# Kernel optimization log

Hardware: AMD Instinct MI355X
Metric: run time of the kernel (lower is better)

## Reference

```python
import math
import jax, jax.numpy as jnp
from jax import lax

D_MODEL = 4096
BATCH = 4
SEQ = 2048
DEPTH = 1
DEC_BATCH = 128
DEC_SEQ = 8
PAST_LEN = 16384

RET_HEADS = 16
RET_DK = 128
RET_DV = 256
RET_QK = RET_HEADS * RET_DK
RET_V = RET_HEADS * RET_DV
RET_CHUNK = 128
ROPE_BASE = 10000.0

S5_WIDTH = D_MODEL // 2
S5_GROUP = 16
S5_GROUPS = S5_WIDTH // S5_GROUP
S5_STATE = 64

X_HEADS = 4
X_WIDTH = D_MODEL // 2
X_HD = X_WIDTH // X_HEADS
MEM_LEN = 256

DN_ALPHA = (2.0 * DEPTH) ** 0.25
DN_BETA = (8.0 * DEPTH) ** -0.25
LN_EPS = 1e-5
GN_EPS = 1e-5

IN_SPLIT_SIZES = (RET_QK, RET_QK, RET_V, RET_V, S5_WIDTH, S5_WIDTH, X_WIDTH, X_WIDTH, D_MODEL, D_MODEL, D_MODEL)
IN_WIDTH = 2 * RET_QK + 2 * RET_V + 2 * S5_WIDTH + 2 * X_WIDTH + 3 * D_MODEL


F32 = jnp.float32


def _split_points():
    pts, acc = [], 0
    for s in IN_SPLIT_SIZES[:-1]:
        acc += s
        pts.append(acc)
    return pts


def layer_norm(x, g, b):
    xf = x.astype(F32)
    mu = jnp.mean(xf, -1, keepdims=True)
    var = jnp.mean(jnp.square(xf - mu), -1, keepdims=True)
    return ((xf - mu) * lax.rsqrt(var + LN_EPS) * g.astype(F32) + b.astype(F32)).astype(x.dtype)


def head_norm(o):
    of = o.astype(F32)
    mu = jnp.mean(of, -1, keepdims=True)
    var = jnp.mean(jnp.square(of - mu), -1, keepdims=True)
    return ((of - mu) * lax.rsqrt(var + GN_EPS)).astype(o.dtype)


def rotary(x, pos):
    half = RET_DK // 2
    inv = 1.0 / (ROPE_BASE ** (jnp.arange(half, dtype=F32) / half))
    ang = pos.astype(F32)[:, None] * inv[None, :]
    cos = jnp.cos(ang)[None, :, None, :]
    sin = jnp.sin(ang)[None, :, None, :]
    xr = x.astype(F32).reshape(x.shape[:-1] + (half, 2))
    x0, x1 = xr[..., 0], xr[..., 1]
    out = jnp.stack([x0 * cos - x1 * sin, x0 * sin + x1 * cos], -1)
    return out.reshape(x.shape).astype(x.dtype)


def ret_log_decay():
    return jnp.log1p(-jnp.exp2(-5.0 - jnp.arange(RET_HEADS, dtype=F32)))


def retention(q, k, v, s0, chunk):
    B, L = q.shape[0], q.shape[1]
    nc = L // chunk
    lg = ret_log_decay()
    idx = jnp.arange(chunk, dtype=F32)
    rel = idx[:, None] - idx[None, :]
    inner = jnp.where(rel[None] >= 0, jnp.exp(lg[:, None, None] * jnp.maximum(rel, 0.0)[None]), 0.0)
    xi = jnp.exp(lg[:, None] * (idx + 1.0)).T[None, :, :, None]
    zeta = jnp.exp(lg[:, None] * (chunk - 1.0 - idx))
    g_chunk = jnp.exp(lg * chunk)[None, :, None, None]

    def to_chunks(t):
        t = t.astype(F32)
        return t.reshape((B, nc, chunk) + t.shape[2:]).swapaxes(0, 1)

    def step(s, inp):
        qc, kc, vc = inp
        sc = jnp.einsum('bihd,bjhd->bhij', qc, kc) * inner[None]
        o = jnp.einsum('bhij,bjhe->bihe', sc, vc) + jnp.einsum('bihd,bhde->bihe', qc, s) * xi
        s_new = g_chunk * s + jnp.einsum('bjhd,bjhe,hj->bhde', kc, vc, zeta)
        return s_new, o

    s_fin, o = lax.scan(step, s0.astype(F32), (to_chunks(q), to_chunks(k), to_chunks(v)))
    o = o.swapaxes(0, 1).reshape(B, L, RET_HEADS, RET_DV)
    return o.astype(v.dtype), s_fin.astype(s0.dtype)


def s5_discretize(a_re, a_im, log_step, b_re, b_im):
    dt = jnp.exp(log_step.astype(F32))[:, None]
    ar, ai = a_re.astype(F32), a_im.astype(F32)
    mag = jnp.exp(dt * ar)
    abar_re = mag * jnp.cos(dt * ai)
    abar_im = mag * jnp.sin(dt * ai)
    den = ar * ar + ai * ai
    x_re = abar_re - 1.0
    f_re = (x_re * ar + abar_im * ai) / den
    f_im = (abar_im * ar - x_re * ai) / den
    br, bi = b_re.astype(F32), b_im.astype(F32)
    bbar_re = f_re[..., None] * br - f_im[..., None] * bi
    bbar_im = f_re[..., None] * bi + f_im[..., None] * br
    return abar_re, abar_im, bbar_re, bbar_im


def s5_branch(u, h0_re, h0_im, a_re, a_im, log_step, b_re, b_im, c_re, c_im, d_skip):
    B, L = u.shape[0], u.shape[1]
    abar_re, abar_im, bbar_re, bbar_im = s5_discretize(a_re, a_im, log_step, b_re, b_im)
    uf = u.astype(F32)
    ug = uf.reshape(B, L, S5_GROUPS, S5_GROUP)
    bu_re = jnp.einsum('blgp,gnp->blgn', ug, bbar_re)
    bu_im = jnp.einsum('blgp,gnp->blgn', ug, bbar_im)
    h0r, h0i = h0_re.astype(F32), h0_im.astype(F32)
    bu_re = bu_re.at[:, 0].add(abar_re * h0r - abar_im * h0i)
    bu_im = bu_im.at[:, 0].add(abar_re * h0i + abar_im * h0r)
    a_r = jnp.broadcast_to(abar_re, bu_re.shape)
    a_i = jnp.broadcast_to(abar_im, bu_im.shape)

    def combine(e1, e2):
        a1r, a1i, b1r, b1i = e1
        a2r, a2i, b2r, b2i = e2
        return (a1r * a2r - a1i * a2i,
                a1r * a2i + a1i * a2r,
                a2r * b1r - a2i * b1i + b2r,
                a2r * b1i + a2i * b1r + b2i)

    _, _, h_re, h_im = lax.associative_scan(combine, (a_r, a_i, bu_re, bu_im), axis=1)
    y = (jnp.einsum('blgn,gpn->blgp', h_re, c_re.astype(F32))
         - jnp.einsum('blgn,gpn->blgp', h_im, c_im.astype(F32)))
    y = y.reshape(B, L, S5_WIDTH) + d_skip.astype(F32) * uf
    return y.astype(u.dtype), h_re[:, -1].astype(h0_re.dtype), h_im[:, -1].astype(h0_im.dtype)


def cross_attend(q, mk, mv):
    s = jnp.einsum('blhd,bmhd->bhlm', q, mk).astype(F32) * (X_HD ** -0.5)
    p = jax.nn.softmax(s, axis=-1).astype(mv.dtype)
    return jnp.einsum('bhlm,bmhd->blhd', p, mv)


def memory_kv(mem, w_mem_kv):
    B = mem.shape[0]
    kv = mem @ w_mem_kv
    mk, mv = jnp.split(kv, 2, axis=-1)
    return mk.reshape(B, MEM_LEN, X_HEADS, X_HD), mv.reshape(B, MEM_LEN, X_HEADS, X_HD)


def mixer_layer(x, pos, s_ret, h_re, h_im, mem_k, mem_v, chunk,
                w_in, a_re, a_im, log_step, b_re, b_im, c_re, c_im, d_skip, w_glu,
                w_proj_a, w_proj_b, w_proj_c, w_out, ln_g, ln_b):
    B, L = x.shape[0], x.shape[1]
    z = x @ w_in
    q, k, v, g_ret, u, g_s5, qx, g_x, m_a, m_b, m_c = jnp.split(z, _split_points(), axis=-1)

    q = rotary(q.reshape(B, L, RET_HEADS, RET_DK), pos)
    k = rotary(k.reshape(B, L, RET_HEADS, RET_DK), pos) * (RET_DK ** -0.5)
    v = v.reshape(B, L, RET_HEADS, RET_DV)
    o_ret, s_ret_new = retention(q, k, v, s_ret, chunk)
    o_ret = head_norm(o_ret).reshape(B, L, RET_V) * jax.nn.silu(g_ret)

    y_s5, h_re_new, h_im_new = s5_branch(u, h_re, h_im, a_re, a_im, log_step, b_re, b_im, c_re, c_im, d_skip)
    gl = jax.nn.gelu(y_s5)
    glu_a, glu_b = jnp.split(gl @ w_glu, 2, axis=-1)
    o_s5 = glu_a * jax.nn.sigmoid(glu_b) * jax.nn.silu(g_s5)

    o_x = cross_attend(qx.reshape(B, L, X_HEADS, X_HD), mem_k, mem_v).reshape(B, L, X_WIDTH) * jax.nn.silu(g_x)

    merged = (jax.nn.sigmoid(m_a) * (o_ret @ w_proj_a)
              + jax.nn.sigmoid(m_b) * (o_s5 @ w_proj_b)
              + jax.nn.sigmoid(m_c) * (o_x @ w_proj_c))
    out = merged @ w_out
    x_new = layer_norm(DN_ALPHA * x + out, ln_g, ln_b)
    return x_new, s_ret_new, h_re_new, h_im_new


def setup_inputs(seed: int = 0) -> dict:
    key = jax.random.key(seed)
    ks = jax.random.split(key, 32)
    nrm = jax.random.normal
    Dp = DEPTH
    inp = {}
    inp["x_prompt"] = nrm(ks[0], (BATCH, SEQ, D_MODEL), F32)
    inp["x_sample"] = nrm(ks[1], (DEC_BATCH, DEC_SEQ, D_MODEL), F32)
    inp["mem_prompt"] = nrm(ks[2], (BATCH, MEM_LEN, D_MODEL), F32)
    inp["state_ret"] = nrm(ks[3], (Dp, DEC_BATCH, RET_HEADS, RET_DK, RET_DV), F32)
    inp["state_s5_re"] = 0.1 * nrm(ks[4], (Dp, DEC_BATCH, S5_GROUPS, S5_STATE), F32)
    inp["state_s5_im"] = 0.1 * nrm(ks[5], (Dp, DEC_BATCH, S5_GROUPS, S5_STATE), F32)
    inp["cache_mem_k"] = nrm(ks[6], (Dp, DEC_BATCH, MEM_LEN, X_HEADS, X_HD), F32)
    inp["cache_mem_v"] = nrm(ks[7], (Dp, DEC_BATCH, MEM_LEN, X_HEADS, X_HD), F32)
    inp["w_in"] = nrm(ks[8], (Dp, D_MODEL, IN_WIDTH), F32) * (D_MODEL ** -0.5)
    inp["w_mem_kv"] = nrm(ks[9], (Dp, D_MODEL, 2 * X_WIDTH), F32) * (D_MODEL ** -0.5)
    inp["s5_a_re"] = -0.5 + 0.01 * nrm(ks[10], (Dp, S5_GROUPS, S5_STATE), F32)
    inp["s5_a_im"] = (jnp.pi * jnp.arange(S5_STATE, dtype=F32))[None, None, :] + 0.01 * nrm(ks[11], (Dp, S5_GROUPS, S5_STATE), F32)
    inp["s5_log_step"] = jax.random.uniform(ks[12], (Dp, S5_GROUPS), F32, minval=math.log(1e-3), maxval=math.log(1e-1))
    inp["s5_b_re"] = nrm(ks[13], (Dp, S5_GROUPS, S5_STATE, S5_GROUP), F32) * ((2.0 * S5_GROUP) ** -0.5)
    inp["s5_b_im"] = nrm(ks[14], (Dp, S5_GROUPS, S5_STATE, S5_GROUP), F32) * ((2.0 * S5_GROUP) ** -0.5)
    inp["s5_c_re"] = nrm(ks[15], (Dp, S5_GROUPS, S5_GROUP, S5_STATE), F32) * ((2.0 * S5_STATE) ** -0.5)
    inp["s5_c_im"] = nrm(ks[16], (Dp, S5_GROUPS, S5_GROUP, S5_STATE), F32) * ((2.0 * S5_STATE) ** -0.5)
    inp["s5_d"] = nrm(ks[17], (Dp, S5_WIDTH), F32)
    inp["w_glu"] = nrm(ks[18], (Dp, S5_WIDTH, 2 * S5_WIDTH), F32) * (S5_WIDTH ** -0.5)
    inp["w_proj_a"] = nrm(ks[19], (Dp, RET_V, D_MODEL), F32) * (RET_V ** -0.5) * DN_BETA
    inp["w_proj_b"] = nrm(ks[20], (Dp, S5_WIDTH, D_MODEL), F32) * (S5_WIDTH ** -0.5) * DN_BETA
    inp["w_proj_c"] = nrm(ks[21], (Dp, X_WIDTH, D_MODEL), F32) * (X_WIDTH ** -0.5) * DN_BETA
    inp["w_out"] = nrm(ks[22], (Dp, D_MODEL, D_MODEL), F32) * (D_MODEL ** -0.5) * DN_BETA
    inp["ln_g"] = 1.0 + 0.01 * nrm(ks[23], (Dp, D_MODEL), F32)
    inp["ln_b"] = 0.01 * nrm(ks[24], (Dp, D_MODEL), F32)
    return inp


def reference(x_prompt, x_sample, mem_prompt, state_ret, state_s5_re, state_s5_im, cache_mem_k, cache_mem_v,
              w_in, w_mem_kv, s5_a_re, s5_a_im, s5_log_step, s5_b_re, s5_b_im, s5_c_re, s5_c_im, s5_d, w_glu,
              w_proj_a, w_proj_b, w_proj_c, w_out, ln_g, ln_b):
    pos_p = jnp.arange(SEQ, dtype=jnp.int32)
    pos_s = PAST_LEN + jnp.arange(DEC_SEQ, dtype=jnp.int32)
    chunk_p = min(RET_CHUNK, SEQ)
    yp, ys = x_prompt, x_sample
    ret_p, hre_p, him_p, mk_p_all, mv_p_all = [], [], [], [], []
    ret_s, hre_s, him_s = [], [], []
    for l in range(DEPTH):
        lw = (w_in[l], s5_a_re[l], s5_a_im[l], s5_log_step[l], s5_b_re[l], s5_b_im[l], s5_c_re[l], s5_c_im[l],
              s5_d[l], w_glu[l], w_proj_a[l], w_proj_b[l], w_proj_c[l], w_out[l], ln_g[l], ln_b[l])
        mk_p, mv_p = memory_kv(mem_prompt, w_mem_kv[l])
        s0 = jnp.zeros((BATCH, RET_HEADS, RET_DK, RET_DV), x_prompt.dtype)
# ... rest of the reference not shown
```

## Files before the change

### kernel.hip

```cpp
#include <hip/hip_runtime.h>
#include <cstdio>
#include <cstdint>
#include <cmath>

#ifndef REP_P0
#define REP_P0 1
#endif
#ifndef REP_P1
#define REP_P1 1
#endif
#ifndef REP_P2
#define REP_P2 1
#endif
#ifndef REP_RP
#define REP_RP REP_P2
#endif
#ifndef REP_XP
#define REP_XP REP_P2
#endif
#ifndef REP_SP
#define REP_SP REP_P2
#endif
#ifndef REP_SS
#define REP_SS REP_P2
// ... 498 lines not shown
                for (int bj = 0; bj < 2; ++bj) { const u32x2 c = gc[(ai * 4 + m) * 2 + bj]; f32x4 o0, o1;
#pragma unroll
                    for (int j = 0; j < 4; ++j) { o0[j] = acc[ai][bj][m][0][j] * ub(c.x, j); o1[j] = acc[ai][bj][m][1][j] * ub(c.y, j); }
                    *(u32x2*)(merged + (size_t)row * LD8 + col0 + bj * 32) = pk8_fp8(o0, o1, 16.f / 255.f); } }
    }
};
struct EpiOut {
    static constexpr bool PERM = true, WIDE = true, MID = false, AFTER_DRAIN = false; static constexpr int MID_T1 = -1, MID_T2 = -1;
    __device__ __forceinline__ void pre(f32x4 (&)[2][2][4][2], const Unit&, int, int, int, int, int) const {}
    const bf16_t* xbf; bf16_t* vb;
    __device__ __forceinline__ void mid(f32x4 (&)[2][2][4][2], const Unit&, int, int, int, int, int) const {}
    __device__ __forceinline__ void operator()(const f32x4 (&acc)[2][2][4][2], const Unit& u, int wr, int wc, int fr, int fq) const {
        const int row0 = u.pm * 256 + wr * 64 + fr, col0 = u.pn * 256 + wc * 64 + 8 * fq;
        u32x4 xw16[16];
#pragma unroll
        for (int ai = 0; ai < 2; ++ai)
#pragma unroll
            for (int m = 0; m < 4; ++m) { const bf16_t* xr = xbf + (size_t)(row0 + ai * 128 + m * 16) * LDX + col0;
#pragma unroll
                for (int bj = 0; bj < 2; ++bj) xw16[(ai * 4 + m) * 2 + bj] = *(const u32x4*)(xr + bj * 32); }
#pragma unroll
        for (int ai = 0; ai < 2; ++ai)
#pragma unroll
            for (int m = 0; m < 4; ++m) { const int row = row0 + ai * 128 + m * 16;
#pragma unroll
                for (int bj = 0; bj < 2; ++bj) { const u32x4 xw = xw16[(ai * 4 + m) * 2 + bj];
                    const f32x4 x0 = {__uint_as_float(xw.x << 16), __uint_as_float(xw.x & 0xffff0000u), __uint_as_float(xw.y << 16), __uint_as_float(xw.y & 0xffff0000u)}, x1 = {__uint_as_float(xw.z << 16), __uint_as_float(xw.z & 0xffff0000u), __uint_as_float(xw.w << 16), __uint_as_float(xw.w & 0xffff0000u)};
                    const f32x4 v0 = x0 * DN_ALPHA + acc[ai][bj][m][0], v1 = x1 * DN_ALPHA + acc[ai][bj][m][1];
                    u32x4 w; w.x = cvt_pk_bf16(v0[0], v0[1]); w.y = cvt_pk_bf16(v0[2], v0[3]); w.z = cvt_pk_bf16(v1[0], v1[1]); w.w = cvt_pk_bf16(v1[2], v1[3]);
                    *(u32x4*)(vb + (size_t)row * ALD + col0 + bj * 32) = w; } }
    }
    __device__ __forceinline__ void quarter(const f32x4 (&q)[2][2][2], const Unit& u, int wr, int wc, int fr, int fq, int ai, int mh) const {
        const int row0 = u.pm * 256 + wr * 64 + fr + ai * 128 + mh * 32, col0 = u.pn * 256 + wc * 64 + 8 * fq;
#pragma unroll
        for (int mm = 0; mm < 2; ++mm) { const int row = row0 + mm * 16; const bf16_t* xr = xbf + (size_t)row * LDX + col0;
#pragma unroll
            for (int bj = 0; bj < 2; ++bj) { const u32x4 xw = *(const u32x4*)(xr + bj * 32);
                    const f32x4 x0 = {__uint_as_float(xw.x << 16), __uint_as_float(xw.x & 0xffff0000u), __uint_as_float(xw.y << 16), __uint_as_float(xw.y & 0xffff0000u)}, x1 = {__uint_as_float(xw.z << 16), __uint_as_float(xw.z & 0xffff0000u), __uint_as_float(xw.w << 16), __uint_as_float(xw.w & 0xffff0000u)};
                const f32x4 v0 = x0 * DN_ALPHA + q[bj][mm][0], v1 = x1 * DN_ALPHA + q[bj][mm][1];
                u32x4 w; w.x = cvt_pk_bf16(v0[0], v0[1]); w.y = cvt_pk_bf16(v0[2], v0[3]); w.z = cvt_pk_bf16(v1[0], v1[1]); w.w = cvt_pk_bf16(v1[2], v1[3]);
                *(u32x4*)(vb + (size_t)row * ALD + col0 + bj * 32) = w; } }
    }
};
struct EpiProjQ {
    static constexpr bool PERM = true, WIDE = true, MID = false, AFTER_DRAIN = false; static constexpr int MID_T1 = -1, MID_T2 = -1;
    const unsigned char* zm8; unsigned char* merged;
    __device__ __forceinline__ void mid(f32x4 (&)[2][2][4][2], const Unit&, int, int, int, int, int) const {}
    __device__ __forceinline__ void pre(f32x4 (&acc)[2][2][4][2], const Unit& u, int wr, int wc, int fr, int fq, int kq) const {
        const int row0 = u.pm * 256 + wr * 64 + fr, col0 = u.pn * 256 + wc * 64 + 8 * fq;
        const unsigned char* zb = zm8 + (size_t)row0 * LDM8 + col0 + (kq < 2 ? 0 : kq - 1) * 4096;
        u32x2 gpre[16];
#pragma unroll
        for (int i = 0; i < 16; ++i) gpre[i] = *(const u32x2*)(zb + (size_t)((i >> 3) * 128 + ((i >> 1) & 3) * 16) * LDM8 + (i & 1) * 32);
#pragma unroll
        for (int ai = 0; ai < 2; ++ai)
#pragma unroll
            for (int m = 0; m < 4; ++m) {
#pragma unroll
                for (int bj = 0; bj < 2; ++bj) { const u32x2 c = gpre[(ai * 4 + m) * 2 + bj];
#pragma unroll
                    for (int n = 0; n < 2; ++n) {
#pragma unroll
                        for (int j = 0; j < 4; ++j) acc[ai][bj][m][n][j] *= ub(c[n], j) * (1.f / 255.f);
                        asm volatile("" : "+v"(acc[ai][bj][m][n])); } } }
    }
    __device__ __forceinline__ void operator()(const f32x4 (&acc)[2][2][4][2], const Unit& u, int wr, int wc, int fr, int fq) const {
        const int row0 = u.pm * 256 + wr * 64 + fr, col0 = u.pn * 256 + wc * 64 + 8 * fq;
#pragma unroll
        for (int ai = 0; ai < 2; ++ai)
#pragma unroll
            for (int m = 0; m < 4; ++m) { const int row = row0 + ai * 128 + m * 16;
#pragma unroll
                for (int bj = 0; bj < 2; ++bj) *(u32x2*)(merged + (size_t)row * LD8 + col0 + bj * 32) = pk8_fp8(acc[ai][bj][m][0], acc[ai][bj][m][1], 16.f); }
    }
    __device__ __forceinline__ void quarter(const f32x4 (&q)[2][2][2], const Unit& u, int wr, int wc, int fr, int fq, int ai, int mh) const {
        const int row0 = u.pm * 256 + wr * 64 + fr + ai * 128 + mh * 32, col0 = u.pn * 256 + wc * 64 + 8 * fq;
#pragma unroll
        for (int mm = 0; mm < 2; ++mm) { const int row = row0 + mm * 16;
#pragma unroll
            for (int bj = 0; bj < 2; ++bj) *(u32x2*)(merged + (size_t)row * LD8 + col0 + bj * 32) = pk8_fp8(q[bj][mm][0], q[bj][mm][1], 16.f); }
    }
};
constexpr int SLAB_BYTES = 262144;
template <class Inner, int NS = 4, bool DEFER = false> struct EpiSplit {
    static constexpr bool PERM = Inner::PERM, WIDE = Inner::WIDE, MID = false, AFTER_DRAIN = true; static constexpr int MID_T1 = -1, MID_T2 = -1;
    static constexpr bool BF = true; static constexpr int SLB = BF ? SLAB_BYTES / 2 : SLAB_BYTES;
    Inner inner; unsigned char* slab; unsigned* ticket; int kq;
    __device__ __forceinline__ void mid(f32x4 (&)[2][2][4][2], const Unit&, int, int, int, int, int) const {}
    __device__ __forceinline__ void operator()(const f32x4 (&)[2][2][4][2], const Unit&, int, int, int, int) const {}
    __device__ __forceinline__ void fused(f32x4 (&acc)[2][2][4][2], const Unit& u, int wr, int wc, int fr, int fq, LAS unsigned char* lds) const {
        inner.pre(acc, u, wr, wc, fr, fq, kq);
        const __amdgpu_buffer_rsrc_t rs = __builtin_amdgcn_make_buffer_rsrc((void*)slab, (short)0, NS * SLB, 0x00020000);
        const int tid = threadIdx.x; const int off = kq * SLB + tid * 16;
#pragma unroll
        for (int a = 0; a < 2; ++a)
#pragma unroll
            for (int b = 0; b < 2; ++b)
#pragma unroll
                for (int m = 0; m < 4; ++m) {
                    if constexpr (BF) { const f32x4 v0 = acc[a][b][m][0], v1 = acc[a][b][m][1]; u32x4 w; w.x = cvt_pk_bf16(v0[0], v0[1]); w.y = cvt_pk_bf16(v0[2], v0[3]); w.z = cvt_pk_bf16(v1[0], v1[1]); w.w = cvt_pk_bf16(v1[2], v1[3]);
                        __builtin_amdgcn_raw_buffer_store_b128(w, rs, off + ((a * 2 + b) * 4 + m) * 8192, 0, 16); }
                    else {
#pragma unroll
                        for (int n = 0; n < 2; ++n) __builtin_amdgcn_raw_buffer_store_b128(__builtin_bit_cast(u32x4, acc[a][b][m][n]), rs, off + (((a * 2 + b) * 4 + m) * 2 + n) * 8192, 0, 16); } }
        if constexpr (!DEFER) join(u, wr, wc, fr, fq);
    }
    __device__ __forceinline__ void finish(const Unit& u) const {
        const int tid = threadIdx.x, wid = tid >> 6, lane = tid & 63; join(u, wid >> 2, wid & 3, lane & 15, lane >> 4);
    }
    __device__ __forceinline__ void join(const Unit& u, int wr, int wc, int fr, int fq) const {
        const __amdgpu_buffer_rsrc_t rs = __builtin_amdgcn_make_buffer_rsrc((void*)slab, (short)0, NS * SLB, 0x00020000);
        const int tid = threadIdx.x;
        asm volatile("s_waitcnt vmcnt(0)" ::: "memory");
        __syncthreads();
        if (tid == 0) { (void)__hip_atomic_fetch_add(ticket, 1u, __ATOMIC_RELAXED, __HIP_MEMORY_SCOPE_AGENT);
            unsigned sp = 0; while (__hip_atomic_load(ticket, __ATOMIC_RELAXED, __HIP_MEMORY_SCOPE_AGENT) < (unsigned)NS) { __builtin_amdgcn_s_sleep(2); if (++sp > (1u << 22)) break; }
            __builtin_amdgcn_fence(__ATOMIC_ACQUIRE, "wavefront"); }
        __syncthreads();
#pragma unroll 1
        for (int part = 0; part < 4 / NS; ++part) {
            const int ai = (NS == 4) ? (kq >> 1) : kq, mh = (NS == 4) ? (kq & 1) : part;
            f32x4 q[2][2][2];
#pragma unroll
            for (int b = 0; b < 2; ++b)
#pragma unroll
                for (int mm = 0; mm < 2; ++mm)
#pragma unroll
                    for (int n = 0; n < 2; ++n) q[b][mm][n] = (f32x4){0.f, 0.f, 0.f, 0.f};
            if constexpr (BF) {
#pragma unroll
                for (int k = 0; k < NS; ++k) { u32x4 t[4];
#pragma unroll
                    for (int b = 0; b < 2; ++b)
#pragma unroll
                        for (int mm = 0; mm < 2; ++mm) t[b * 2 + mm] = __builtin_amdgcn_raw_buffer_load_b128(rs, k * SLB + tid * 16 + (((ai * 2 + b) * 4 + 2 * mh + mm) * 8192), 0, 16);
#pragma unroll
                    for (int b = 0; b < 2; ++b)
#pragma unroll
                        for (int mm = 0; mm < 2; ++mm) { const u32x4 w = t[b * 2 + mm];
                            q[b][mm][0] += (f32x4){__uint_as_float(w.x << 16), __uint_as_float(w.x & 0xffff0000u), __uint_as_float(w.y << 16), __uint_as_float(w.y & 0xffff0000u)};
                            q[b][mm][1] += (f32x4){__uint_as_float(w.z << 16), __uint_as_float(w.z & 0xffff0000u), __uint_as_float(w.w << 16), __uint_as_float(w.w & 0xffff0000u)}; } }
            } else {
#pragma unroll
                for (int k = 0; k < NS; ++k) { u32x4 t[8];
#pragma unroll
                    for (int b = 0; b < 2; ++b)
#pragma unroll
                        for (int mm = 0; mm < 2; ++mm)
#pragma unroll
                            for (int n = 0; n < 2; ++n) t[(b * 2 + mm) * 2 + n] = __builtin_amdgcn_raw_buffer_load_b128(rs, k * SLB + tid * 16 + ((((ai * 2 + b) * 4 + 2 * mh + mm) * 2 + n) * 8192), 0, 16);
#pragma unroll
                    for (int b = 0; b < 2; ++b)
#pragma unroll
                        for (int mm = 0; mm < 2; ++mm)
#pragma unroll
                            for (int n = 0; n < 2; ++n) q[b][mm][n] += __builtin_bit_cast(f32x4, t[(b * 2 + mm) * 2 + n]); }
            }
            inner.quarter(q, u, wr, wc, fr, fq, ai, mh);
        }
    }
};
struct OneUnit {
    Unit u;
    __device__ __forceinline__ bool next(int i, Unit& o) const { o = u; return i == 0; }
    __device__ __forceinline__ void a_ready(const Unit&) const {}
    __device__ __forceinline__ void done(const Unit&) const {}
};
struct Args { const float* in[25]; float* out; unsigned char* ws; int ph_lo, ph_hi; float lg2g[16]; };
struct Ctx {
    const float* const* in; float* out; unsigned char* ws; const float* lg2g;
    bf16_t *XB, *MEMB, *WIN, *WMKV, *WGLU, *WCAT, *WOUT, *Z, *ACAT, *GL, *MERGED, *KVB; float* ROPE; unsigned char* S5T; unsigned char* A8;
    int tid, lane, wave, G, bid;
};

template <int ROWMAP, bool F8OUT = false>
__device__ __forceinline__ void p0_transpose_item(const float* W, int N, bf16_t* WT, int ldk, int koff, LAS float* scr, int kb, int nb, int lane) {
    const int k0 = 64 * kb, n0 = 32 * nb;
#pragma unroll 8
    for (int i = 0; i < 32; ++i) { const int kk = 2 * i + (lane >> 5); scr[kk * 33 + (lane & 31)] = W[(size_t)(k0 + kk) * N + n0 + (lane & 31)]; }
    asm volatile("s_waitcnt lgkmcnt(0)" ::: "memory");
    const int c = lane & 7;
#pragma unroll
    for (int j = 0; j < 4; ++j) { const int n = (lane >> 3) + 8 * j; const LAS float* s = scr + (8 * c) * 33 + n;
        u32x4 o; o.x = cvt_pk_bf16(s[0 * 33], s[1 * 33]); o.y = cvt_pk_bf16(s[2 * 33], s[3 * 33]); o.z = cvt_pk_bf16(s[4 * 33], s[5 * 33]); o.w = cvt_pk_bf16(s[6 * 33], s[7 * 33]);
        int nn = n0 + n;
        if (ROWMAP == 1) { nn = (nn < 2048) ? (256 * (nn >> 7) + (nn & 127)) : (256 * ((nn - 2048) >> 7) + 128 + (nn & 127)); }
        if constexpr (F8OUT) { const f32x4 lo = {s[0 * 33], s[1 * 33], s[2 * 33], s[3 * 33]}, hi = {s[4 * 33], s[5 * 33], s[6 * 33], s[7 * 33]};
            *(u32x2*)((unsigned char*)WT + (size_t)nn * ldk + koff + k0 + 8 * c) = pk8_fp8(lo, hi, 128.f); }
        else *(u32x4*)(WT + (size_t)nn * ldk + koff + k0 + 8 * c) = o; }
    asm volatile("s_waitcnt lgkmcnt(0)" ::: "memory");
}
__device__ __forceinline__ void p0_win_item(const float* W, bf16_t* WB, unsigned char* W8, LAS float* scr, int kb, int nb, int lane) {
    const int k0 = 64 * kb, n0 = 32 * nb, N = 32768;
#pragma unroll 8
    for (int i = 0; i < 32; ++i) { const int kk = 2 * i + (lane >> 5); scr[kk * 33 + (lane & 31)] = W[(size_t)(k0 + kk) * N + n0 + (lane & 31)]; }
// ... 498 lines not shown
    for (int s = 0; s < 4; ++s)
#pragma unroll
        for (int nt = 0; nt < 2; ++nt) { const f32x4 x0 = g.x[s][nt][0], x1 = g.x[s][nt][1];
            u32x4 wv; wv.x = cvt_pk_bf16(x0[0], x0[1]); wv.y = cvt_pk_bf16(x0[2], x0[3]); wv.z = cvt_pk_bf16(x1[0], x1[1]); wv.w = cvt_pk_bf16(x1[2], x1[3]);
            S2[nt] = mfma16(g.a[s], __builtin_bit_cast(bf16x8, wv), S2[nt]); }
}
__device__ __forceinline__ void xs_vload(f32x4 (&vv)[16], const float* vp, int k0) {
#pragma unroll
    for (int kk = 0; kk < 16; ++kk) vv[kk] = *(const f32x4*)(vp + (size_t)(k0 + kk) * 2048);
}
__device__ __forceinline__ void xs_vfma(const f32x4 (&vv)[16], f32x4 (&o)[8], const LAS float* PT, int key0) {
#pragma unroll
    for (int kk = 0; kk < 16; ++kk) { const f32x4 p0 = *(const LAS f32x4*)(PT + (key0 + kk) * 8), p1 = *(const LAS f32x4*)(PT + (key0 + kk) * 8 + 4);
#pragma unroll
        for (int i = 0; i < 4; ++i) { o[i] += vv[kk] * p0[i]; o[4 + i] += vv[kk] * p1[i]; } }
}
__device__ __forceinline__ void xattn_sample_unit(const Ctx& C, LAS unsigned char* lds, int b, int hx) {
    const int lane = C.lane, w = C.wave, fr = lane & 15, gq = lane >> 4;
    LAS float* Ssm = (LAS float*)lds;
    LAS float* PT = (LAS float*)(lds + 8192);
    LAS float* red = (LAS float*)(lds + 16384);
    const bf16_t* Z = C.Z; const float* CK = C.in[6]; const float* CV = C.in[7];
    const size_t t0 = (size_t)TP + (size_t)b * 8;
    f32x4 S2[2] = {(f32x4){0.f, 0.f, 0.f, 0.f}, (f32x4){0.f, 0.f, 0.f, 0.f}};
    const bf16_t* zq = Z + (t0 + (fr & 7)) * ZLD + ZQX + hx * 512 + 8 * gq;
    const float* kp = CK + ((size_t)(b * 256 + 32 * w + fr) * 4 + hx) * 512 + 8 * gq;
    const int kg = w >> 1, e4 = 256 * (w & 1) + 4 * lane;
    const float* vp = CV + ((size_t)(b * 256 + 64 * kg) * 4 + hx) * 512 + e4;
    unsigned gpre[2];
#pragma unroll
    for (int j = 0; j < 2; ++j) gpre[j] = *(const unsigned*)gate8(Z, t0 + w, ZGX, hx * 512 + 4 * lane + 256 * j);
    __syncthreads();
    { XsK ga, gb;
      xs_kload(ga, zq, kp, 0, fr);
      xs_kload(gb, zq, kp, 1, fr); xs_kmma(ga, S2);
      xs_kload(ga, zq, kp, 2, fr); xs_kmma(gb, S2);
      xs_kload(gb, zq, kp, 3, fr); xs_kmma(ga, S2);
      xs_kmma(gb, S2); }
    f32x4 va[16], vb[16];
    xs_vload(va, vp, 0);
    if (gq < 2) {
#pragma unroll
        for (int nt = 0; nt < 2; ++nt)
#pragma unroll
            for (int r = 0; r < 4; ++r) Ssm[(4 * gq + r) * 256 + 32 * w + 16 * nt + fr] = S2[nt][r]; }
    __syncthreads();
    { const f32x4 sv = *(const LAS f32x4*)(Ssm + w * 256 + 4 * lane);
      const float mx = wave_max(fmaxf(fmaxf(sv[0], sv[1]), fmaxf(sv[2], sv[3])));
      f32x4 e; e[0] = __expf(sv[0] - mx); e[1] = __expf(sv[1] - mx); e[2] = __expf(sv[2] - mx); e[3] = __expf(sv[3] - mx);
      const float inv = 1.0f / wave_sum((e[0] + e[1]) + (e[2] + e[3]));
#pragma unroll
      for (int j = 0; j < 4; ++j) PT[(4 * lane + j) * 8 + w] = e[j] * inv; }
    __syncthreads();
    { f32x4 o[8];
#pragma unroll
      for (int i = 0; i < 8; ++i) o[i] = (f32x4){0.f, 0.f, 0.f, 0.f};
      xs_vload(vb, vp, 16); xs_vfma(va, o, PT, 64 * kg);
      xs_vload(va, vp, 32); xs_vfma(vb, o, PT, 64 * kg + 16);
      xs_vload(vb, vp, 48); xs_vfma(va, o, PT, 64 * kg + 32);
      xs_vfma(vb, o, PT, 64 * kg + 48);
#pragma unroll
      for (int i = 0; i < 8; ++i) *(LAS f32x4*)(red + (kg * 8 + i) * 512 + e4) = o[i]; }
    __syncthreads();
#pragma unroll
    for (int j = 0; j < 2; ++j) { const int e = 4 * lane + 256 * j; f32x4 a = (f32x4){0.f, 0.f, 0.f, 0.f};
#pragma unroll
        for (int kg2 = 0; kg2 < 4; ++kg2) a += *(const LAS f32x4*)(red + (kg2 * 8 + w) * 512 + e);
        float g4[4]; unpack4_fp8(gpre[j], g4);
        *(unsigned*)(C.A8 + (t0 + w) * LDA8 + AC_X + hx * 512 + e) = pk4_fp8(a[0] * g4[0] * (ACS / GSC), a[1] * g4[1] * (ACS / GSC), a[2] * g4[2] * (ACS / GSC), a[3] * g4[3] * (ACS / GSC)); }
}

constexpr int U_RP = 64, U_XP = 256, U_SP = 512, U_SS = 512, U_XS = 512, U_RS = 2048;
constexpr int U_TOTAL = U_RP + U_XP + U_SP + U_SS + U_XS + U_RS;
__device__ __forceinline__ int q_fetch(const Ctx& C, unsigned* q, volatile LAS unsigned* slot) {
    __syncthreads();
    if (C.tid == 0) *slot = __hip_atomic_fetch_add(q, 1u, __ATOMIC_RELAXED, __HIP_MEMORY_SCOPE_AGENT);
    __syncthreads();
    return (int)__builtin_amdgcn_readfirstlane(*slot);
}
#define Q_LOOP(qptr, N, U, CALL) do { int id = q_fetch(C, (qptr), slot); \
    _Pragma("unroll 1") while (id < (N)) { unsigned nx_ = 0u; if (C.tid == 0) nx_ = __hip_atomic_fetch_add((qptr), 1u, __ATOMIC_RELAXED, __HIP_MEMORY_SCOPE_AGENT); \
        id %= (U); CALL; __syncthreads(); if (C.tid == 0) *slot = nx_; __syncthreads(); id = (int)__builtin_amdgcn_readfirstlane(*slot); } } while (0)
#ifndef P2_NSTREAM
#define P2_NSTREAM 4
#endif
__device__ __forceinline__ void p2_streams(const Ctx& C, LAS unsigned char* lds, unsigned* queue, volatile LAS unsigned* slot) {
#ifndef DIS_XS
#pragma unroll 1
    Q_LOOP(queue + 256, REP_XS * U_XS, U_XS, xattn_sample_unit(C, lds, id >> 2, id & 3));
#endif
#ifndef DIS_RS
    ret_sample_stream(C, lds, queue + 320, slot, REP_RS * U_RS);
#endif
}
__device__ __forceinline__ void p2_mixers(const Ctx& C, LAS unsigned char* lds, unsigned* queue, volatile LAS unsigned* slot) {
    if (((C.bid >> 3) & 7) < P2_NSTREAM) p2_streams(C, lds, queue, slot);
#ifndef DIS_RP
#pragma unroll 1
    for (;;) { int id = q_fetch(C, queue, slot); if (id >= REP_RP * U_RP) break; id %= U_RP; ret_prompt_unit(C, lds, id >> 4, id & 15); }
#endif
#ifndef DIS_XP
#pragma unroll 1
    Q_LOOP(queue + 64, REP_XP * U_XP, U_XP, xattn_prompt_unit(C, lds, id >> 6, (id >> 4) & 3, id & 15));
#endif
#ifndef DIS_SP
#pragma unroll 1
    Q_LOOP(queue + 128, REP_SP * U_SP, U_SP, s5_prompt_unit(C, lds, id >> 7, id & 127));
#endif
#ifndef DIS_SS
#pragma unroll 1
    Q_LOOP(queue + 192, REP_SS * U_SS, U_SS, s5_sample_unit(C, lds, id & 127, id >> 7));
#endif
    p2_streams(C, lds, queue, slot);
}

__device__ __forceinline__ void p6_layernorm(const Ctx& C) {
    const int gw = C.bid * 8 + C.wave, NGW = C.G * 8;
    const float* lg = C.in[23]; const float* lb = C.in[24];
    f32x4 gg[16], bb[16];
#pragma unroll
    for (int j = 0; j < 8; ++j) { const int c4 = 128 * j + 2 * C.lane;
        gg[2 * j] = ((const f32x4*)lg)[c4]; gg[2 * j + 1] = ((const f32x4*)lg)[c4 + 1]; bb[2 * j] = ((const f32x4*)lb)[c4]; bb[2 * j + 1] = ((const f32x4*)lb)[c4 + 1]; }
    u32x4 wn[8];
    if (gw < TT) { const u32x4* vp = (const u32x4*)(C.ACAT + (size_t)gw * ALD) + C.lane;
#pragma unroll
        for (int j = 0; j < 8; ++j) wn[j] = vp[64 * j]; }
#pragma unroll 1
    for (int row = gw; row < TT; row += NGW) {
        f32x4 v[16]; float s = 0.f;
#pragma unroll
        for (int j = 0; j < 8; ++j) { const u32x4 w = wn[j];
            v[2 * j] = (f32x4){__uint_as_float(w.x << 16), __uint_as_float(w.x & 0xffff0000u), __uint_as_float(w.y << 16), __uint_as_float(w.y & 0xffff0000u)};
            v[2 * j + 1] = (f32x4){__uint_as_float(w.z << 16), __uint_as_float(w.z & 0xffff0000u), __uint_as_float(w.w << 16), __uint_as_float(w.w & 0xffff0000u)};
            s += ((v[2 * j][0] + v[2 * j][1]) + (v[2 * j][2] + v[2 * j][3])) + ((v[2 * j + 1][0] + v[2 * j + 1][1]) + (v[2 * j + 1][2] + v[2 * j + 1][3])); }
        if (row + NGW < TT) { const u32x4* vp = (const u32x4*)(C.ACAT + (size_t)(row + NGW) * ALD) + C.lane;
#pragma unroll
            for (int j = 0; j < 8; ++j) wn[j] = vp[64 * j]; }
        const float mean = wave_sum(s) * (1.f / DM); float q = 0.f;
#pragma unroll
        for (int j = 0; j < 16; ++j) { v[j] = v[j] - mean; q += (v[j][0] * v[j][0] + v[j][1] * v[j][1]) + (v[j][2] * v[j][2] + v[j][3] * v[j][3]); }
        const float rstd = rsqrtf(wave_sum(q) * (1.f / DM) + 1e-5f);
        f32x4* op = (f32x4*)(C.out + (size_t)row * DM) + 2 * C.lane;
#pragma unroll
        for (int j = 0; j < 8; ++j) { op[128 * j] = v[2 * j] * rstd * gg[2 * j] + bb[2 * j]; op[128 * j + 1] = v[2 * j + 1] * rstd * gg[2 * j + 1] + bb[2 * j + 1]; }
    }
}

__global__ void __launch_bounds__(512, 2) mk_fwd(Args args) {
    extern __shared__ __attribute__((aligned(16))) unsigned char lds_raw[];
    LAS unsigned char* lds = (LAS unsigned char*)lds_raw;
    Ctx C;
    C.in = args.in; C.out = args.out; C.ws = args.ws; C.lg2g = args.lg2g;
    C.tid = threadIdx.x; C.lane = C.tid & 63; C.wave = __builtin_amdgcn_readfirstlane(C.tid >> 6); C.G = gridDim.x; C.bid = blockIdx.x;
    unsigned char* ws = args.ws;
    C.XB = (bf16_t*)(ws + WS_XB); C.MEMB = (bf16_t*)(ws + WS_MEMB); C.WIN = (bf16_t*)(ws + WS_WIN); C.WMKV = (bf16_t*)(ws + WS_WMKV); C.WGLU = (bf16_t*)(ws + WS_WGLU);
    C.WCAT = (bf16_t*)(ws + WS_WCAT); C.WOUT = (bf16_t*)(ws + WS_WOUT); C.Z = (bf16_t*)(ws + WS_Z); C.ACAT = (bf16_t*)(ws + WS_ACAT); C.A8 = ws + WS_ACAT; C.GL = (bf16_t*)(ws + WS_GL);
    C.MERGED = (bf16_t*)(ws + WS_MERGED); C.KVB = (bf16_t*)(ws + WS_KVB); C.ROPE = (float*)(ws + WS_ROPE); C.S5T = ws + WS_S5;
    unsigned* ctl = (unsigned*)(ws + WS_CTL);
    volatile LAS unsigned* MISC = (volatile LAS unsigned*)(lds + LDS_BYTES - 64);
    if (C.tid < 16) MISC[C.tid] = 0u;
    __syncthreads();
    const int lo = args.ph_lo, hi = args.ph_hi;
    const bool use_bar = (hi - lo) > 1;
    XcdBarrier bar; bar.bar = ctl + CW_BAR; bar.x = 0; bar.st = nullptr;
    if (use_bar) bar = xcd_barrier_post(ctl + CW_BAR, MISC + 8);
#define IN(k) (lo <= (k) && (k) < hi)
    const int su_tl = C.bid >> 2, su_kq = C.bid & 3;
    unsigned char* su_slab = ws + WS_SLAB + (size_t)su_tl * 4 * SLAB_BYTES;
#define SEAM(k) do { if (IN(k) && IN((k) + 1)) xcd_barrier(bar); } while (0)

#ifndef DIS_P0
    if (IN(0)) {
#pragma unroll 1
        for (int rep = 0; rep < REP_P0; ++rep) { if (rep) xcd_barrier(bar); p0_prologue(C, lds); } }
#endif
    SEAM(0);
    if (IN(1)) {
#ifndef DIS_P1A
        {
          pg8::Gemm g{(const bf16_t*)(ws + WS_XB8), (const bf16_t*)(ws + WS_WIN8), TT, 24576, DM / 2, LD8 / 2, LD8 / 2}; pg8::StaticOrder S; S.init(TT, 24576, C.G, C.bid); EpiZ E{C.Z, C.ROPE, C.lg2g, 2, ws + WS_ZM8};
          pg8::gemm_phase<EpiZ, pg8::StaticOrder, PG8_ALIGN, PG8_SP2, true>(lds, g, S, E); }
        {
          pg8::Gemm g{C.XB, C.WIN, TT, 8192, DM, LDX, LDX}; pg8::StaticOrder S; S.init(TT, 8192, C.G, C.G - 1 - C.bid); EpiZ E{C.Z, C.ROPE, C.lg2g, 1, ws + WS_ZM8};
          pg8::gemm_phase<EpiZ, pg8::StaticOrder, PG8_ALIGN, PG8_SP2>(lds, g, S, E); }
#endif
#ifndef DIS_P1B
        if (C.bid < 128) {
          const int mt = C.bid >> 1, mh2 = C.bid & 1;
          pg8::Gemm g{C.MEMB + mh2 * 2048, C.WMKV + mh2 * 2048, 1024, DM, 2048, LDX, LDX}; OneUnit S{Unit{mt >> 4, mt & 15}};
          EpiSplit<EpiKV, 2> E{EpiKV{C.out + O_MK, C.out + O_MV, C.KVB}, ws + WS_SLAB + (size_t)mt * 4 * SLAB_BYTES, ctl + CW_TICKET + (0 * 64 + mt) * 64, mh2};
          pg8::gemm_phase<EpiSplit<EpiKV, 2>, OneUnit, false, PG8_SP2>(lds, g, S, E); }
#endif
    } SEAM(1);
    if (IN(2)) { p2_mixers(C, lds, ctl + CW_QUEUE, MISC + 4); }
    SEAM(2);
#ifndef DIS_P3
    if (IN(3)) {
        OneUnit SU{Unit{32 + (su_tl >> 4), su_tl & 15}}; EpiSplit<EpiGlu, 4, true> ES{EpiGlu{C.Z, C.A8}, su_slab, ctl + CW_TICKET + (1 * 64 + su_tl) * 64, su_kq};
        { pg8::Gemm g{C.GL + su_kq * 256, C.WGLU + su_kq * 256, TT, DM, 256, LDG8 / 2, LDG8 / 2, 0x7c78};
          pg8::gemm_phase<EpiSplit<EpiGlu, 4, true>, OneUnit, false, PG8_SP2, true>(lds, g, SU, ES); }
        { pg8::Gemm g{C.GL, C.WGLU, TP, DM, 1024, LDG8 / 2, LDG8 / 2, 0x7c78}; pg8::StaticOrder S; S.init(TP, DM, C.G, C.bid); EpiGlu E{C.Z, C.A8};
          pg8::gemm_phase<EpiGlu, pg8::StaticOrder, PG8_ALIGN, PG8_SP2, true>(lds, g, S, E); }
        ES.finish(SU.u); }
#endif
    SEAM(3);
#ifndef DIS_P4
    if (IN(4)) {
        OneUnit SU{Unit{32 + (su_tl >> 4), su_tl & 15}}; EpiSplit<EpiProjQ, 4, true> ES{EpiProjQ{ws + WS_ZM8, (unsigned char*)C.MERGED}, su_slab, ctl + CW_TICKET + (2 * 64 + su_tl) * 64, su_kq};
        { pg8::Gemm g{C.ACAT + su_kq * 1024, C.WCAT + su_kq * 1024, TT, DM, 1024, LDA8 / 2, LDA8 / 2, 0x7c78};
          pg8::gemm_phase<EpiSplit<EpiProjQ, 4, true>, OneUnit, false, PG8_SP2, true>(lds, g, SU, ES); }
        { pg8::Gemm g{C.ACAT, C.WCAT, TP, DM, 4096, LDA8 / 2, LDA8 / 2, 0x7c78}; pg8::StaticOrder S; S.init(TP, DM, C.G, C.bid); EpiProj E{ws + WS_ZM8, (unsigned char*)C.MERGED};
          pg8::gemm_phase<EpiProj, pg8::StaticOrder, PG8_ALIGN, PG8_SP2, true>(lds, g, S, E); }
        ES.finish(SU.u); }
#endif
    SEAM(4);
#ifndef DIS_P5
    if (IN(5)) {
        OneUnit SU{Unit{32 + (su_tl >> 4), su_tl & 15}}; EpiSplit<EpiOut, 4, true> ES{EpiOut{C.XB, C.ACAT}, su_slab, ctl + CW_TICKET + (3 * 64 + su_tl) * 64, su_kq};
        { pg8::Gemm g{C.MERGED + su_kq * 512, C.WOUT + su_kq * 512, TT, DM, 512, LD8 / 2, LD8 / 2, 0x7b78};
          pg8::gemm_phase<EpiSplit<EpiOut, 4, true>, OneUnit, false, PG8_SP2, true>(lds, g, SU, ES); }
        { pg8::Gemm g{C.MERGED, C.WOUT, TP, DM, DM / 2, LD8 / 2, LD8 / 2, 0x7b78}; pg8::StaticOrder S; S.init(TP, DM, C.G, C.bid); EpiOut E{C.XB, C.ACAT};
          pg8::gemm_phase<EpiOut, pg8::StaticOrder, PG8_ALIGN, PG8_SP2, true>(lds, g, S, E); }
        ES.finish(SU.u); }
#endif
    SEAM(5);
#ifndef DIS_P6
    if (IN(6)) { p6_layernorm(C); }
#endif
#undef IN
#undef SEAM
}

extern "C" void kernel_launch(void* const* d_in, const int* in_sizes, int n_in, void* d_out, int out_size, void* d_ws, size_t ws_size, hipStream_t stream) {
    static int grid = 0;
    if (grid == 0) {
        if (n_in != 25 || (size_t)out_size != O_END || ws_size < WS_END) { fprintf(stderr, "kernel_launch: unexpected shapes (n_in %d, out %d, ws %zu)\n", n_in, out_size, ws_size); grid = -1; return; }
        int dev = 0, cus = 0, per_cu = 0;
        if (hipGetDevice(&dev) != hipSuccess || hipDeviceGetAttribute(&cus, hipDeviceAttributeMultiprocessorCount, dev) != hipSuccess) { grid = -1; return; }
        if (hipFuncSetAttribute((const void*)mk_fwd, hipFuncAttributeMaxDynamicSharedMemorySize, LDS_BYTES) != hipSuccess) { fprintf(stderr, "kernel_launch: hipFuncSetAttribute failed\n"); grid = -1; return; }
        if (hipOccupancyMaxActiveBlocksPerMultiprocessor(&per_cu, (const void*)mk_fwd, 512, LDS_BYTES) != hipSuccess || per_cu < 1) fprintf(stderr, "kernel_launch: occupancy query says %d\n", per_cu);
        (void)hipGetLastError();
        grid = cus;
        if (grid != 256) { fprintf(stderr, "kernel_launch: built for 256 CUs, found %d\n", cus); grid = -1; return; }
    }
    if (grid < 0) return;
    (void)hipMemsetAsync((char*)d_ws + WS_CTL, 0, CTL_ZERO_BYTES, stream);
    Args a{};
    for (int i = 0; i < 25; ++i) a.in[i] = (const float*)d_in[i];
    a.out = (float*)d_out; a.ws = (unsigned char*)d_ws;
    for (int h = 0; h < 16; ++h) a.lg2g[h] = (float)(log1p(-exp2(-5.0 - (double)h)) / log(2.0));
    constexpr int NPH = 7;
    if (MK_N_LAUNCHES == 1) { a.ph_lo = 0; a.ph_hi = NPH; hipLaunchKernelGGL(mk_fwd, dim3(grid), dim3(512), LDS_BYTES, stream, a); }
    else for (int p = 0; p < NPH; ++p) { a.ph_lo = p; a.ph_hi = p + 1; hipLaunchKernelGGL(mk_fwd, dim3(grid), dim3(512), LDS_BYTES, stream, a); }
}
```

Before: 2.371 ms.

## Move split-K sample GEMMs after prompt GEMMs and drop deferred join

The split-K sample-token GEMMs in phases 3-5 previously ran first on every block, with their cross-block join deferred until after the prompt GEMM. They now run after the prompt GEMM, only on the first 256 blocks, and join immediately. The join logic is folded back into the fused epilogue, and the DEFER template parameter is removed. Separately, the number of block groups that run the sample streams in phase 2 is reduced from 4 to 3, which shifts work toward the prompt retention and cross-attention queues. The reordering can leave the sample-GEMM blocks on the critical path at the end of each phase, and the ticket spin-wait now sits right after the store.

```diff
diff --git a/kernel.hip b/kernel.hip
--- a/kernel.hip
+++ b/kernel.hip
@@ -604,7 +604,7 @@
     }
 };
 constexpr int SLAB_BYTES = 262144;
-template <class Inner, int NS = 4, bool DEFER = false> struct EpiSplit {
+template <class Inner, int NS = 4> struct EpiSplit {
     static constexpr bool PERM = Inner::PERM, WIDE = Inner::WIDE, MID = false, AFTER_DRAIN = true; static constexpr int MID_T1 = -1, MID_T2 = -1;
     static constexpr bool BF = true; static constexpr int SLB = BF ? SLAB_BYTES / 2 : SLAB_BYTES;
     Inner inner; unsigned char* slab; unsigned* ticket; int kq;
@@ -625,14 +625,6 @@
                     else {
 #pragma unroll
                         for (int n = 0; n < 2; ++n) __builtin_amdgcn_raw_buffer_store_b128(__builtin_bit_cast(u32x4, acc[a][b][m][n]), rs, off + (((a * 2 + b) * 4 + m) * 2 + n) * 8192, 0, 16); } }
-        if constexpr (!DEFER) join(u, wr, wc, fr, fq);
-    }
-    __device__ __forceinline__ void finish(const Unit& u) const {
-        const int tid = threadIdx.x, wid = tid >> 6, lane = tid & 63; join(u, wid >> 2, wid & 3, lane & 15, lane >> 4);
-    }
-    __device__ __forceinline__ void join(const Unit& u, int wr, int wc, int fr, int fq) const {
-        const __amdgpu_buffer_rsrc_t rs = __builtin_amdgcn_make_buffer_rsrc((void*)slab, (short)0, NS * SLB, 0x00020000);
-        const int tid = threadIdx.x;
         asm volatile("s_waitcnt vmcnt(0)" ::: "memory");
         __syncthreads();
         if (tid == 0) { (void)__hip_atomic_fetch_add(ticket, 1u, __ATOMIC_RELAXED, __HIP_MEMORY_SCOPE_AGENT);
@@ -1297,7 +1289,7 @@
     _Pragma("unroll 1") while (id < (N)) { unsigned nx_ = 0u; if (C.tid == 0) nx_ = __hip_atomic_fetch_add((qptr), 1u, __ATOMIC_RELAXED, __HIP_MEMORY_SCOPE_AGENT); \
         id %= (U); CALL; __syncthreads(); if (C.tid == 0) *slot = nx_; __syncthreads(); id = (int)__builtin_amdgcn_readfirstlane(*slot); } } while (0)
 #ifndef P2_NSTREAM
-#define P2_NSTREAM 4
+#define P2_NSTREAM 3
 #endif
 __device__ __forceinline__ void p2_streams(const Ctx& C, LAS unsigned char* lds, unsigned* queue, volatile LAS unsigned* slot) {
 #ifndef DIS_XS
@@ -1411,32 +1403,29 @@
     SEAM(2);
 #ifndef DIS_P3
     if (IN(3)) {
-        OneUnit SU{Unit{32 + (su_tl >> 4), su_tl & 15}}; EpiSplit<EpiGlu, 4, true> ES{EpiGlu{C.Z, C.A8}, su_slab, ctl + CW_TICKET + (1 * 64 + su_tl) * 64, su_kq};
-        { pg8::Gemm g{C.GL + su_kq * 256, C.WGLU + su_kq * 256, TT, DM, 256, LDG8 / 2, LDG8 / 2, 0x7c78};
-          pg8::gemm_phase<EpiSplit<EpiGlu, 4, true>, OneUnit, false, PG8_SP2, true>(lds, g, SU, ES); }
         { pg8::Gemm g{C.GL, C.WGLU, TP, DM, 1024, LDG8 / 2, LDG8 / 2, 0x7c78}; pg8::StaticOrder S; S.init(TP, DM, C.G, C.bid); EpiGlu E{C.Z, C.A8};
           pg8::gemm_phase<EpiGlu, pg8::StaticOrder, PG8_ALIGN, PG8_SP2, true>(lds, g, S, E); }
-        ES.finish(SU.u); }
+        if (C.bid < 256) { pg8::Gemm g{C.GL + su_kq * 256, C.WGLU + su_kq * 256, TT, DM, 256, LDG8 / 2, LDG8 / 2, 0x7c78}; OneUnit S{Unit{32 + (su_tl >> 4), su_tl & 15}};
+          EpiSplit<EpiGlu> E{EpiGlu{C.Z, C.A8}, su_slab, ctl + CW_TICKET + (1 * 64 + su_tl) * 64, su_kq};
+          pg8::gemm_phase<EpiSplit<EpiGlu>, OneUnit, false, PG8_SP2, true>(lds, g, S, E); } }
 #endif
     SEAM(3);
 #ifndef DIS_P4
     if (IN(4)) {
-        OneUnit SU{Unit{32 + (su_tl >> 4), su_tl & 15}}; EpiSplit<EpiProjQ, 4, true> ES{EpiProjQ{ws + WS_ZM8, (unsigned char*)C.MERGED}, su_slab, ctl + CW_TICKET + (2 * 64 + su_tl) * 64, su_kq};
-        { pg8::Gemm g{C.ACAT + su_kq * 1024, C.WCAT + su_kq * 1024, TT, DM, 1024, LDA8 / 2, LDA8 / 2, 0x7c78};
-          pg8::gemm_phase<EpiSplit<EpiProjQ, 4, true>, OneUnit, false, PG8_SP2, true>(lds, g, SU, ES); }
         { pg8::Gemm g{C.ACAT, C.WCAT, TP, DM, 4096, LDA8 / 2, LDA8 / 2, 0x7c78}; pg8::StaticOrder S; S.init(TP, DM, C.G, C.bid); EpiProj E{ws + WS_ZM8, (unsigned char*)C.MERGED};
           pg8::gemm_phase<EpiProj, pg8::StaticOrder, PG8_ALIGN, PG8_SP2, true>(lds, g, S, E); }
-        ES.finish(SU.u); }
+        if (C.bid < 256) { pg8::Gemm g{C.ACAT + su_kq * 1024, C.WCAT + su_kq * 1024, TT, DM, 1024, LDA8 / 2, LDA8 / 2, 0x7c78}; OneUnit S{Unit{32 + (su_tl >> 4), su_tl & 15}};
+          EpiSplit<EpiProjQ> E{EpiProjQ{ws + WS_ZM8, (unsigned char*)C.MERGED}, su_slab, ctl + CW_TICKET + (2 * 64 + su_tl) * 64, su_kq};
+          pg8::gemm_phase<EpiSplit<EpiProjQ>, OneUnit, false, PG8_SP2, true>(lds, g, S, E); } }
 #endif
     SEAM(4);
 #ifndef DIS_P5
     if (IN(5)) {
-        OneUnit SU{Unit{32 + (su_tl >> 4), su_tl & 15}}; EpiSplit<EpiOut, 4, true> ES{EpiOut{C.XB, C.ACAT}, su_slab, ctl + CW_TICKET + (3 * 64 + su_tl) * 64, su_kq};
-        { pg8::Gemm g{C.MERGED + su_kq * 512, C.WOUT + su_kq * 512, TT, DM, 512, LD8 / 2, LD8 / 2, 0x7b78};
-          pg8::gemm_phase<EpiSplit<EpiOut, 4, true>, OneUnit, false, PG8_SP2, true>(lds, g, SU, ES); }
         { pg8::Gemm g{C.MERGED, C.WOUT, TP, DM, DM / 2, LD8 / 2, LD8 / 2, 0x7b78}; pg8::StaticOrder S; S.init(TP, DM, C.G, C.bid); EpiOut E{C.XB, C.ACAT};
           pg8::gemm_phase<EpiOut, pg8::StaticOrder, PG8_ALIGN, PG8_SP2, true>(lds, g, S, E); }
-        ES.finish(SU.u); }
+        if (C.bid < 256) { pg8::Gemm g{C.MERGED + su_kq * 512, C.WOUT + su_kq * 512, TT, DM, 512, LD8 / 2, LD8 / 2, 0x7b78}; OneUnit S{Unit{32 + (su_tl >> 4), su_tl & 15}};
+          EpiSplit<EpiOut> E{EpiOut{C.XB, C.ACAT}, su_slab, ctl + CW_TICKET + (3 * 64 + su_tl) * 64, su_kq};
+          pg8::gemm_phase<EpiSplit<EpiOut>, OneUnit, false, PG8_SP2, true>(lds, g, S, E); } }
 #endif
     SEAM(5);
 #ifndef DIS_P6
```

Measured after the change: 2.366 ms. No clear change (-0.2%).
